# Kernel tuning notes

Measured on AMD Instinct MI355X. Metric: run time of the kernel, lower is better.

## Reference

```python
"""Hybrid parallel-branch decoder layer (Griffin-style gated merge).

One layer over all positions, causal:
  h      = RMSNorm(x)
  [attn q,k,v | z_attn | conv B,C,v | z_conv | mem q | z_mem | merge gates] = h @ w_in   (one combined input projection)
  branch A: LongNet dilated causal attention, 3 head groups with (window, dilation) = (128,1),(512,4),(2048,16),
            keys gathered by stride, QK-norm, NoPE, groups combined per head slot by softmax denominators,
            times SiLU(z_attn)
  branch B: short gated conv  B * causal_dwconv3(C * v), times SiLU(z_conv)
  branch M: 4-head cross-attention into 256 RMS-normed memory tokens, QK-norm, times SiLU(z_mem)
  each branch -> D_MODEL via its own projection, merged by per-channel sigmoid gates, then w_out, residual add.
Inputs: x (BATCH, SEQ, D_MODEL), mem (BATCH, 256, D_MODEL) plus weights. Output: (BATCH, SEQ, D_MODEL).
"""
import jax, jax.numpy as jnp
from jax import lax
import numpy as np

D_MODEL = 2048
BATCH = 16
SEQ = 2048
DEPTH = 1

HEAD_DIM = 128
ATTN_PATTERNS = ((128, 1), (512, 4), (2048, 16))
N_GROUPS = len(ATTN_PATTERNS)
HEADS_PER_GROUP = 4
ATTN_QKV = N_GROUPS * HEADS_PER_GROUP * HEAD_DIM
ATTN_OUT = HEADS_PER_GROUP * HEAD_DIM
BLK = 128
CONV_WIDTH = 1024
CONV_K = 3
MEM_LEN = 256
MEM_HEADS = 4
MEM_HEAD_DIM = 256
MEM_W = MEM_HEADS * MEM_HEAD_DIM
N_BRANCH = 3
EPS = 1e-6

SPLIT_SIZES = (ATTN_QKV, ATTN_QKV, ATTN_QKV, ATTN_OUT,
               CONV_WIDTH, CONV_WIDTH, CONV_WIDTH, CONV_WIDTH,
               MEM_W, MEM_W, N_BRANCH * D_MODEL)
IN_COLS = int(sum(SPLIT_SIZES))
SPLIT_IDX = [int(i) for i in np.cumsum(SPLIT_SIZES)[:-1]]


def rms_norm(t, g):
    tf = t.astype(jnp.float32)
    y = tf * lax.rsqrt(jnp.mean(tf * tf, axis=-1, keepdims=True) + EPS) * g.astype(jnp.float32)
    return y.astype(t.dtype)


def banded_causal_attn(q, k, v, span):
    """q,k,v: (N, L, H, E). Query i attends keys i-span..i. Returns out (N,L,H,E) f32, lse (N,L,H) f32."""
    N, L, H, E = q.shape
    nb = -(-L // BLK)
    pad = nb * BLK - L
    q = jnp.pad(q, ((0, 0), (0, pad), (0, 0), (0, 0)))
    k = jnp.pad(k, ((0, 0), (BLK, pad), (0, 0), (0, 0)))
    v = jnp.pad(v, ((0, 0), (BLK, pad), (0, 0), (0, 0)))
    qb = q.reshape(N, nb, BLK, H, E)

    def two_blocks(t):
        t = t.reshape(N, nb + 1, BLK, H, E)
        return jnp.concatenate([t[:, :-1], t[:, 1:]], axis=2)

    kb, vb = two_blocks(k), two_blocks(v)
    s = jnp.einsum('nbqhe,nbkhe->nbhqk', qb.astype(jnp.float32), kb.astype(jnp.float32)) * (E ** -0.5)
    qpos = jnp.arange(BLK)[:, None] + BLK
    kpos = jnp.arange(2 * BLK)[None, :]
    rel = qpos - kpos
    band = (rel >= 0) & (rel <= span)
    valid = (jnp.arange(nb)[:, None] * BLK + kpos - BLK) >= 0
    mask = band[None] & valid[:, None, :]
    s = jnp.where(mask[None, :, None], s, -jnp.inf)
    m = jnp.max(s, axis=-1, keepdims=True)
    p = jnp.exp(s - m)
    den = jnp.sum(p, axis=-1, keepdims=True)
    o = jnp.einsum('nbhqk,nbkhe->nbqhe', p / den, vb.astype(jnp.float32))
    lse = (m + jnp.log(den))[..., 0]
    o = o.reshape(N, nb * BLK, H, E)[:, :L]
    lse = lse.transpose(0, 1, 3, 2).reshape(N, nb * BLK, H)[:, :L]
    return o, lse


def dilated_causal_attn(q, k, v, window, dilation):
    """Query t attends t, t-d, t-2d, ..., t-window (keys gathered by stride d). q,k,v: (B,S,H,E)."""
    B, S, H, E = q.shape
    L = S // dilation

    def to_classes(t):
        return t.reshape(B, L, dilation, H, E).transpose(0, 2, 1, 3, 4).reshape(B * dilation, L, H, E)

    o, lse = banded_causal_attn(to_classes(q), to_classes(k), to_classes(v), window // dilation)
    o = o.reshape(B, dilation, L, H, E).transpose(0, 2, 1, 3, 4).reshape(B, S, H, E)
    lse = lse.reshape(B, dilation, L, H).transpose(0, 2, 1, 3).reshape(B, S, H)
    return o, lse


def setup_inputs(seed: int = 0) -> dict:
    key = jax.random.key(seed)
    ks = jax.random.split(key, 16)
    f32 = jnp.float32

    def w(k, shape, fan_in):
        return jax.random.normal(k, shape, f32) * (fan_in ** -0.5)

    def gain(k, shape):
        return 1.0 + 0.02 * jax.random.normal(k, shape, f32)

    return {
        "x": jax.random.normal(ks[0], (BATCH, SEQ, D_MODEL), f32),
        "mem": jax.random.normal(ks[1], (BATCH, MEM_LEN, D_MODEL), f32),
        "norm_g": gain(ks[2], (D_MODEL,)),
        "mem_norm_g": gain(ks[3], (D_MODEL,)),
        "w_in": w(ks[4], (D_MODEL, IN_COLS), D_MODEL),
        "attn_q_norm": gain(ks[5], (N_GROUPS, HEAD_DIM)),
        "attn_k_norm": gain(ks[6], (N_GROUPS, HEAD_DIM)),
        "conv_w": w(ks[7], (CONV_K, CONV_WIDTH), CONV_K),
        "mem_w_kv": w(ks[8], (D_MODEL, 2 * MEM_W), D_MODEL),
        "mem_q_norm": gain(ks[9], (MEM_HEAD_DIM,)),
        "mem_k_norm": gain(ks[10], (MEM_HEAD_DIM,)),
        "w_br_attn": w(ks[11], (ATTN_OUT, D_MODEL), ATTN_OUT),
        "w_br_conv": w(ks[12], (CONV_WIDTH, D_MODEL), CONV_WIDTH),
        "w_br_mem": w(ks[13], (MEM_W, D_MODEL), MEM_W),
        "w_out": w(ks[14], (D_MODEL, D_MODEL), D_MODEL),
    }


def reference(x, mem, norm_g, mem_norm_g, w_in, attn_q_norm, attn_k_norm, conv_w,
              mem_w_kv, mem_q_norm, mem_k_norm, w_br_attn, w_br_conv, w_br_mem, w_out):
    B, S, D = x.shape
    for _layer in range(DEPTH):
        h = rms_norm(x, norm_g)
        proj = jnp.einsum('bsd,dc->bsc', h, w_in)
        (q, k, v, z_attn, conv_b, conv_c, conv_v, z_conv,
         mem_q, z_mem, gates) = jnp.split(proj, SPLIT_IDX, axis=-1)

        q = q.reshape(B, S, N_GROUPS, HEADS_PER_GROUP, HEAD_DIM)
        k = k.reshape(B, S, N_GROUPS, HEADS_PER_GROUP, HEAD_DIM)
        v = v.reshape(B, S, N_GROUPS, HEADS_PER_GROUP, HEAD_DIM)
        outs, lses = [], []
        for g, (window, dilation) in enumerate(ATTN_PATTERNS):
            qg = rms_norm(q[:, :, g], attn_q_norm[g])
            kg = rms_norm(k[:, :, g], attn_k_norm[g])
            o, lse = dilated_causal_attn(qg, kg, v[:, :, g], window, dilation)
            outs.append(o)
            lses.append(lse)
        alpha = jax.nn.softmax(jnp.stack(lses, axis=0), axis=0)
        a = jnp.sum(alpha[..., None] * jnp.stack(outs, axis=0), axis=0)
        a = a.reshape(B, S, ATTN_OUT).astype(x.dtype) * jax.nn.silu(z_attn)

        u = conv_c * conv_v
        y = sum(conv_w[j] * jnp.pad(u, ((0, 0), (j, 0), (0, 0)))[:, :S] for j in range(CONV_K))
        c = conv_b * y * jax.nn.silu(z_conv)

        mh = rms_norm(mem, mem_norm_g)
        mkv = jnp.einsum('bmd,dc->bmc', mh, mem_w_kv)
        mk, mv = jnp.split(mkv, 2, axis=-1)
        M = mem.shape[1]
        mq = rms_norm(mem_q.reshape(B, S, MEM_HEADS, MEM_HEAD_DIM), mem_q_norm)
        mk = rms_norm(mk.reshape(B, M, MEM_HEADS, MEM_HEAD_DIM), mem_k_norm)
        mv = mv.reshape(B, M, MEM_HEADS, MEM_HEAD_DIM)
        ms = jnp.einsum('bshe,bmhe->bhsm', mq.astype(jnp.float32), mk.astype(jnp.float32)) * (MEM_HEAD_DIM ** -0.5)
        mp = jax.nn.softmax(ms, axis=-1)
        mo = jnp.einsum('bhsm,bmhe->bshe', mp, mv.astype(jnp.float32))
        mo = mo.reshape(B, S, MEM_W).astype(x.dtype) * jax.nn.silu(z_mem)

        gt = jax.nn.sigmoid(gates.astype(jnp.float32).reshape(B, S, N_BRANCH, D)).astype(x.dtype)
        merged = (gt[:, :, 0] * jnp.einsum('bsc,cd->bsd', a, w_br_attn)
                  + gt[:, :, 1] * jnp.einsum('bsc,cd->bsd', c, w_br_conv)
                  + gt[:, :, 2] * jnp.einsum('bsc,cd->bsd', mo, w_br_mem))
        x = x + jnp.einsum('bsd,de->bse', merged, w_out)
    return x
```

## Files before the change

### kernel.hip

```cpp
#include <hip/hip_runtime.h>
#include <hip/hip_cooperative_groups.h>
#include <cstdio>
namespace cg = cooperative_groups;

#ifndef ONE_LAUNCH
#define ONE_LAUNCH 1
#endif

#ifndef REP_MASK
#define REP_MASK 0
#endif
#define REP_BAND 1
#ifndef PG8_SP2
#define PG8_SP2 1
#endif
#define LAS __attribute__((address_space(3)))
typedef unsigned short bf16_t;
typedef short bf16x8 __attribute__((ext_vector_type(8)));
typedef short s16x4 __attribute__((ext_vector_type(4)));
typedef float f32x4 __attribute__((ext_vector_type(4)));
typedef unsigned u32x4 __attribute__((ext_vector_type(4)));
typedef unsigned u32x2 __attribute__((ext_vector_type(2)));

constexpr int DM = 2048, SEQ = 2048, NB = 16, NTOK = NB * SEQ;
constexpr int PC = 17408;
constexpr int PS = 11264;
constexpr int HT = NTOK / 2;
constexpr int C_Q = 0, C_K = 1536, C_V = 3072, C_ZA = 4608, C_CB = 5120, C_CC = 6144, C_CV = 7168, C_ZC = 8192, C_MQ = 9216, C_ZM = 10240, C_G = 11264;
constexpr int ACTW = 2560;
constexpr int LDP = 2048 + 64;
constexpr float EPSF = 1e-6f;
constexpr int NTHR = 512;
constexpr int LDS_BYTES = 149504;

constexpr size_t WS_WIN = 0;
constexpr size_t WS_WKV = WS_WIN + (size_t)PC * LDP * 2;
constexpr size_t WS_WBR = WS_WKV + (size_t)DM * DM * 2;
constexpr size_t WS_WOUT = WS_WBR + (size_t)DM * ACTW * 2;
constexpr size_t WS_MH = WS_WOUT + (size_t)DM * DM * 2;
constexpr size_t WS_MKV = WS_MH + (size_t)4096 * DM * 2;
constexpr size_t WS_PROJ = WS_MKV + (size_t)4096 * DM * 2;
constexpr size_t WS_OG = WS_PROJ + (size_t)HT * PS * 2;
constexpr size_t WS_LSE = WS_OG + (size_t)HT * 1536 * 2;
constexpr size_t WS_ACT = WS_LSE + (size_t)HT * 12 * 4;
constexpr size_t WS_GF = WS_ACT + (size_t)HT * ACTW * 2;
constexpr size_t WS_MB = WS_GF + (size_t)HT * 6144 * 2;
constexpr size_t WS_H = WS_MB + (size_t)HT * DM * 2;
constexpr size_t WS_END = WS_H + (size_t)NTOK * LDP * 2;
constexpr size_t OUT_H_OFF = (size_t)HT * DM * 4;

__device__ __forceinline__ float bflo(unsigned w) { return __uint_as_float(w << 16); }
__device__ __forceinline__ float bfhi(unsigned w) { return __uint_as_float(w & 0xffff0000u); }
typedef __bf16 bf16x2_t __attribute__((ext_vector_type(2)));
typedef float f32x2_t __attribute__((ext_vector_type(2)));
__device__ __forceinline__ unsigned cvt_pk_bf16(float lo, float hi) { f32x2_t v = {lo, hi}; bf16x2_t b = __builtin_convertvector(v, bf16x2_t); return __builtin_bit_cast(unsigned, b); }
__device__ __forceinline__ float sigmoidf_(float x) { return __builtin_amdgcn_rcpf(1.0f + __builtin_amdgcn_exp2f(x * -1.4426950408889634f)); }
__device__ __forceinline__ float siluf_(float x) { return x * __builtin_amdgcn_rcpf(1.0f + __builtin_amdgcn_exp2f(x * -1.4426950408889634f)); }

namespace pg8 {
constexpr int BM = 256, BK = 64, HALF = 128, HTB = HALF * BK * 2, STAGE_BYTES = 8 * HTB, NXCD = 8, WGM = 8;
__host__ __device__ __forceinline__ int lds_byte(int r, int c) { const int st = (r >> 4) * 2 + (c >> 5), rr = r & 15, cc = c & 31, ob = rr * 64 + cc * 2; return st * 1024 + (ob ^ (((ob >> 9) & 1) << 5)); }
__host__ __device__ __forceinline__ void stage_rc(int b, int& R, int& C) { const int st = b / 1024, sb = b % 1024, swz = sb ^ (((sb >> 9) & 1) << 5); R = (st >> 1) * 16 + swz / 64; C = (st & 1) * 32 + (swz % 64) / 2; }
__host__ __device__ __forceinline__ int perm32(int rho) { const int n = rho >> 4, i = rho & 15; return 8 * (i >> 2) + 4 * n + (i & 3); }
struct Unit { int pm, pn; };
struct Gemm { const bf16_t* A; const bf16_t* Bt; int M, N, K, lda, ldb; };
struct StaticOrder {
    int nM, nN, nwg, G, c;
    __device__ void init(int M, int N, int G_, int c_) { nM = M / BM; nN = N / BM; nwg = nM * nN; G = G_; c = c_; }
    __device__ bool next(int i, Unit& u) const {
        const long L = (long)i * G + c; if (L >= nwg) return false;
        int wgid = (int)L; { const int q = nwg / NXCD, r = nwg % NXCD, xcd = wgid % NXCD, off = wgid / NXCD; wgid = (xcd < r ? xcd * (q + 1) : r * (q + 1) + (xcd - r) * q) + off; }
        const int nig = WGM * nN, gid = wgid / nig, fm = gid * WGM, gsz = (nM - fm) < WGM ? (nM - fm) : WGM;
        u.pm = fm + ((wgid % nig) % gsz); u.pn = (wgid % nig) / gsz; return true;
    }
};

struct Epi;
template <class Epi, class Sched>
__device__ __forceinline__ void gemm_phase(LAS unsigned char* lds, const Gemm g, const Sched& S, const Epi& E, const int tid) {
    const int wid = __builtin_amdgcn_readfirstlane(tid >> 6), lane = tid & 63, wr = wid >> 2, wc = wid & 3, fr = lane & 15, fq = lane >> 4;
    const int K = g.K, nt = K / BK;
    unsigned voffA[2], voffB[2];
#pragma unroll
    for (int i = 0; i < 2; ++i) { int R, C; stage_rc(tid * 16 + i * 8192, R, C); const int Rb = 2 * (R & ~31) + (E.perm() ? perm32(R & 31) : (R & 31));
        voffA[i] = (unsigned)(R * g.lda + C) * 2u; voffB[i] = (unsigned)(Rb * g.ldb + C) * 2u; }
    const size_t kstep = (size_t)(BK * 2);
    const size_t hstepA = (size_t)HALF * g.lda * 2, hstepB = (size_t)32 * g.ldb * 2;
    const size_t tstepA = 2 * hstepA, tstepB = (size_t)BM * g.ldb * 2;
    const unsigned ldsw = (unsigned)wid * 1024u;
    const int aoff = lds_byte(wr * 64 + fr, fq * 8), boff = lds_byte(wc * 32 + fr, fq * 8);
#define PG8_SA(b, h) (((b) * 2 + (h)) * HTB)
#define PG8_SB(b, h) ((4 + (b) * 2 + (h)) * HTB)
#define PG8_STAGE(bufoff, gbase, voff) do { _Pragma("unroll") for (int _i = 0; _i < 2; ++_i) \
        __builtin_amdgcn_global_load_lds((const unsigned*)((const char*)(gbase) + (voff)[_i]), (LAS unsigned*)(lds + (bufoff) + ldsw + _i * 8192), 16, 0, 0); } while (0)
#define PG8_LDA(dst, b, h) do { _Pragma("unroll") for (int m = 0; m < 4; ++m) _Pragma("unroll") for (int k = 0; k < 2; ++k) dst[m][k] = *(const LAS bf16x8*)(lds + PG8_SA(b, h) + aoff + m * 2048 + k * 1024); } while (0)
#define PG8_LDB(dst, b, h) do { _Pragma("unroll") for (int n = 0; n < 2; ++n) _Pragma("unroll") for (int k = 0; k < 2; ++k) dst[n][k] = *(const LAS bf16x8*)(lds + PG8_SB(b, h) + boff + n * 2048 + k * 1024); } while (0)
#define PG8_MMA(ai, bj, At, Bt) do { __builtin_amdgcn_s_setprio(1); _Pragma("unroll") for (int m = 0; m < 4; ++m) _Pragma("unroll") for (int n = 0; n < 2; ++n) _Pragma("unroll") for (int k = 0; k < 2; ++k) \
        acc[ai][bj][m][n] = __builtin_amdgcn_mfma_f32_16x16x32_bf16(Bt[n][k], At[m][k], acc[ai][bj][m][n], 0, 0, 0); __builtin_amdgcn_s_setprio(0); } while (0)
#define PG8_WAIT_V(n) asm volatile("s_waitcnt vmcnt(" #n ")" ::: "memory")
#define PG8_WAIT_L(n) asm volatile("s_waitcnt lgkmcnt(" #n ")" ::: "memory")
#define PG8_BAR __builtin_amdgcn_s_barrier()
#define PG8_SCHED __builtin_amdgcn_sched_barrier(0)
    Unit cur, nxt; int ui = 0;
    if (!S.next(0, cur)) return;
    f32x4 acc[2][2][4][2];
#pragma unroll
    for (int a = 0; a < 2; ++a)
#pragma unroll
        for (int b = 0; b < 2; ++b)
#pragma unroll
            for (int m = 0; m < 4; ++m)
#pragma unroll
                for (int n = 0; n < 2; ++n) acc[a][b][m][n] = (f32x4){0.f, 0.f, 0.f, 0.f};
    bf16x8 At[4][2], B0[2][2], B1[2][2];
    const char* cA = (const char*)g.A + (size_t)cur.pm * tstepA; const char* cB = (const char*)g.Bt + (size_t)cur.pn * tstepB;
#if PG8_SP2
    PG8_STAGE(PG8_SB(0, 0), cB, voffB); PG8_STAGE(PG8_SB(0, 1), cB + hstepB, voffB); PG8_STAGE(PG8_SA(0, 0), cA, voffA); PG8_STAGE(PG8_SA(0, 1), cA + hstepA, voffA);
    if (wr == 1) PG8_BAR;
    PG8_WAIT_V(2); PG8_BAR;
    PG8_STAGE(PG8_SB(1, 0), cB + kstep, voffB); PG8_STAGE(PG8_SA(1, 0), cA + kstep, voffA); PG8_STAGE(PG8_SB(1, 1), cB + hstepB + kstep, voffB);
    PG8_WAIT_V(6); PG8_BAR;
#else
    PG8_STAGE(PG8_SB(0, 0), cB, voffB); PG8_STAGE(PG8_SA(0, 0), cA, voffA); PG8_STAGE(PG8_SB(0, 1), cB + hstepB, voffB); PG8_STAGE(PG8_SA(0, 1), cA + hstepA, voffA);
    if (wr == 1) PG8_BAR;
    PG8_WAIT_V(4); PG8_BAR;
    PG8_STAGE(PG8_SB(1, 0), cB + kstep, voffB); PG8_STAGE(PG8_SA(1, 0), cA + kstep, voffA); PG8_STAGE(PG8_SB(1, 1), cB + hstepB + kstep, voffB);
    PG8_WAIT_V(6); PG8_BAR;
#endif
    for (;;) {
        const bool has_next = S.next(ui + 1, nxt);
        const char* nA = has_next ? (const char*)g.A + (size_t)nxt.pm * tstepA : cA; const char* nB = has_next ? (const char*)g.Bt + (size_t)nxt.pn * tstepB : cB;
        for (int t = 0; t < nt; t += 2) {
            const bool last = (t == nt - 2);
            const char* a1 = cA + (size_t)(t + 1) * kstep;
            const char* a2 = last ? nA : cA + (size_t)(t + 2) * kstep; const char* b2 = last ? nB : cB + (size_t)(t + 2) * kstep;
            const char* a3 = a2 + kstep; const char* b3 = b2 + kstep;
            if (E.has_mid() && (t == 8 || t == 24)) E.mid(acc, cur, tid, t == 8 ? 0 : 1);
#if PG8_SP2
            PG8_LDB(B0, 0, 0); PG8_LDB(B1, 0, 1); PG8_SCHED; PG8_LDA(At, 0, 0); PG8_STAGE(PG8_SA(1, 1), a1 + hstepA, voffA);
            PG8_WAIT_V(8); PG8_WAIT_L(0); PG8_BAR; PG8_MMA(0, 0, At, B0); PG8_MMA(0, 1, At, B1); PG8_BAR; PG8_SCHED;
            PG8_LDA(At, 0, 1); PG8_STAGE(PG8_SB(0, 0), b2, voffB); PG8_STAGE(PG8_SB(0, 1), b2 + hstepB, voffB); PG8_STAGE(PG8_SA(0, 0), a2, voffA);
            PG8_WAIT_V(8); PG8_WAIT_L(0); PG8_BAR; PG8_MMA(1, 0, At, B0); PG8_MMA(1, 1, At, B1); PG8_BAR; PG8_SCHED;
            PG8_LDB(B0, 1, 0); PG8_LDB(B1, 1, 1); PG8_SCHED; PG8_LDA(At, 1, 0); PG8_STAGE(PG8_SA(0, 1), a2 + hstepA, voffA);
            PG8_WAIT_V(8); PG8_WAIT_L(0); PG8_BAR; PG8_MMA(0, 0, At, B0); PG8_MMA(0, 1, At, B1); PG8_BAR; PG8_SCHED;
            PG8_LDA(At, 1, 1); PG8_STAGE(PG8_SB(1, 0), b3, voffB); PG8_STAGE(PG8_SB(1, 1), b3 + hstepB, voffB); PG8_STAGE(PG8_SA(1, 0), a3, voffA);
            PG8_WAIT_V(8); PG8_WAIT_L(0); PG8_BAR; PG8_MMA(1, 0, At, B0); PG8_MMA(1, 1, At, B1); PG8_BAR; PG8_SCHED;
#else
            PG8_LDB(B0, 0, 0); PG8_SCHED; PG8_LDA(At, 0, 0); PG8_STAGE(PG8_SA(1, 1), a1 + hstepA, voffA);
            PG8_WAIT_L(8); PG8_BAR; PG8_WAIT_L(0); PG8_MMA(0, 0, At, B0); PG8_BAR; PG8_SCHED;
            PG8_LDB(B1, 0, 1); PG8_STAGE(PG8_SB(0, 0), b2, voffB);
            PG8_BAR; PG8_WAIT_L(0); PG8_MMA(0, 1, At, B1); PG8_BAR;
            PG8_LDA(At, 0, 1); PG8_STAGE(PG8_SA(0, 0), a2, voffA);
            PG8_BAR; PG8_WAIT_L(0); PG8_MMA(1, 0, At, B0); PG8_BAR; PG8_SCHED;
            PG8_STAGE(PG8_SB(0, 1), b2 + hstepB, voffB);
            PG8_WAIT_V(6); PG8_BAR; PG8_MMA(1, 1, At, B1); PG8_BAR;
            PG8_LDB(B0, 1, 0); PG8_SCHED; PG8_LDA(At, 1, 0); PG8_STAGE(PG8_SA(0, 1), a2 + hstepA, voffA);
            PG8_WAIT_L(8); PG8_BAR; PG8_WAIT_L(0); PG8_MMA(0, 0, At, B0); PG8_BAR; PG8_SCHED;
            PG8_LDB(B1, 1, 1); PG8_STAGE(PG8_SB(1, 0), b3, voffB);
            PG8_BAR; PG8_WAIT_L(0); PG8_MMA(0, 1, At, B1); PG8_BAR;
            PG8_LDA(At, 1, 1); PG8_STAGE(PG8_SA(1, 0), a3, voffA);
            PG8_BAR; PG8_WAIT_L(0); PG8_MMA(1, 0, At, B0); PG8_BAR; PG8_SCHED;
            PG8_STAGE(PG8_SB(1, 1), b3 + hstepB, voffB);
            PG8_WAIT_V(6); PG8_BAR; PG8_MMA(1, 1, At, B1); PG8_BAR;
#endif
        }
        if (wr == 0) PG8_BAR;
        E(acc, cur, wr, wc, fr, fq, tid);
        if (!has_next) break;
#pragma unroll
        for (int a = 0; a < 2; ++a)
#pragma unroll
            for (int b = 0; b < 2; ++b)
#pragma unroll
                for (int m = 0; m < 4; ++m)
#pragma unroll
                    for (int n = 0; n < 2; ++n) acc[a][b][m][n] = (f32x4){0.f, 0.f, 0.f, 0.f};
        cur = nxt; cA = nA; cB = nB; ++ui;
        if (wr == 1) PG8_BAR;
    }
    PG8_WAIT_V(0);
    PG8_BAR;
#undef PG8_SA
#undef PG8_SB
#undef PG8_STAGE
#undef PG8_LDA
#undef PG8_LDB
#undef PG8_MMA
#undef PG8_WAIT_V
#undef PG8_WAIT_L
#undef PG8_BAR
#undef PG8_SCHED
}

struct Epi {
    int kind; void* p0; const void* p1; void* p2; int ldc, gpn0;
    __device__ __forceinline__ bool perm() const { return kind != 4; }
    __device__ __forceinline__ bool has_mid() const { return kind == 5; }
    __device__ __forceinline__ void mid(f32x4 (&acc)[2][2][4][2], const Unit& u, int tid, int which) const {
        const u32x4* ga = (const u32x4*)p1 + ((size_t)(u.pm * 24 + 8 * which + u.pn) * 16) * 512 + tid; const u32x4* gb = ga + (size_t)8 * 16 * 512;
        u32x4 x[16];
#pragma unroll
// ... 198 lines not shown
    BandItem I; const int g = it >> 9, idx = it & 511, dsh = 2 * g, d = 1 << dsh, nqb = 16 >> dsh;
    I.qb = idx % nqb; int rest = idx / nqb; const int r = rest % d; rest /= d; I.h = rest & 3; const int bl = rest >> 2;
    I.g = g; I.d = d; I.row0 = (size_t)bl * SEQ + r; I.qp = PROJ + I.row0 * PS + g * 512 + I.h * 128; I.rstride = d * PS; return I;
}
__device__ __forceinline__ void attn_banded_run(LAS unsigned char* lds, const bf16_t* __restrict__ PROJ, const float* __restrict__ aqn, const float* __restrict__ akn, bf16_t* __restrict__ OG, float* __restrict__ LSE,
                                                int bx, int G_, const int tid) {
    constexpr int HD = 128; typedef AttnGeo<HD> G;
    const int w = __builtin_amdgcn_readfirstlane(tid >> 6), lane = tid & 63, lq = lane & 15, g4 = lane >> 4;
    LAS unsigned char* kl = lds; LAS unsigned char* vl = lds + 256 * G::KSTR;
    const int n = (1536 - bx + G_ - 1) / G_;
    if (n <= 0) return;
    u32x4 rk[G::NPC], rv[G::NPC], rq[G::NKS];
    { const BandItem I = band_decode(bx, PROJ); const int jb = I.qb * 128 - 128;
      issue_rows<HD>(rk, I.qp + C_K, I.rstride, jb, tid); issue_rows<HD>(rv, I.qp + C_V, I.rstride, jb, tid); issue_q<HD>(rq, I.qp + (unsigned)(I.qb * 128 + 16 * w + lq) * (unsigned)I.rstride, g4); }
    { unsigned zl = 0u; asm volatile("" : "+v"(zl));
      for (int p = tid; p < 16 * G::PPR; p += NTHR) *(LAS u32x4*)(vl + (256 + p / G::PPR) * G::VSTR + (p % G::PPR) * 16) = (u32x4){zl, zl, zl, zl}; }
#pragma unroll 1
    for (int k = 0; k < n; ++k) {
        const BandItem I = band_decode(bx + k * G_, PROJ);
        const int jbase = I.qb * 128 - 128, qi = I.qb * 128 + 16 * w + lq;
        write_k<HD>(kl, rk, jbase, akn + I.g * 128, tid);
        write_v<HD>(vl, rv, jbase, tid);
        bf16x8 qf[G::NKS];
        norm_q<HD>(qf, rq, aqn + I.g * 128, 0.08838834764831845f * 1.4426950408889634f, g4);
        __syncthreads();
        { const int kn = (k + 1 < n) ? k + 1 : k; const BandItem J = band_decode(bx + kn * G_, PROJ); const int jb = J.qb * 128 - 128;
          issue_rows<HD>(rk, J.qp + C_K, J.rstride, jb, tid); issue_rows<HD>(rv, J.qp + C_V, J.rstride, jb, tid); issue_q<HD>(rq, J.qp + (unsigned)(J.qb * 128 + 16 * w + lq) * (unsigned)J.rstride, g4); }
        f32x4 S[10];
        float NEG = -__builtin_inff(); asm volatile("" : "+v"(NEG));
#pragma unroll
        for (int t = 0; t < 9; ++t) {
            const int kt = w + t;
            if (jbase + kt * 16 >= 0) {
                f32x4 sv = (f32x4){0.f, 0.f, 0.f, 0.f};
#pragma unroll
                for (int ks = 0; ks < G::NKS; ++ks) { const bf16x8 kf = *(const LAS bf16x8*)(kl + (kt * 16 + lq) * G::KSTR + ks * 64 + g4 * 16); sv = __builtin_amdgcn_mfma_f32_16x16x32_bf16(kf, qf[ks], sv, 0, 0, 0); }
                if (t == 0) {
#pragma unroll
                    for (int r = 0; r < 4; ++r) sv[r] = (4 * g4 + r >= lq) ? sv[r] : NEG; }
                if (t == 8) {
#pragma unroll
                    for (int r = 0; r < 4; ++r) sv[r] = (4 * g4 + r <= lq) ? sv[r] : NEG; }
                S[t] = sv;
            } else S[t] = (f32x4){NEG, NEG, NEG, NEG};
        }
        S[9] = (f32x4){NEG, NEG, NEG, NEG};
        float mx = NEG;
#pragma unroll
        for (int t = 0; t < 9; ++t)
#pragma unroll
            for (int r = 0; r < 4; ++r) mx = fmaxf(mx, S[t][r]);
        mx = fmaxf(mx, __shfl_xor(mx, 16)); mx = fmaxf(mx, __shfl_xor(mx, 32));
        float l = 0.f;
#pragma unroll
        for (int t = 0; t < 10; ++t)
#pragma unroll
            for (int r = 0; r < 4; ++r) { const float pv = __builtin_amdgcn_exp2f(S[t][r] - mx); l += pv; S[t][r] = pv; }
        l += __shfl_xor(l, 16); l += __shfl_xor(l, 32);
        f32x4 O[G::NDT];
#pragma unroll
        for (int dt = 0; dt < G::NDT; ++dt) O[dt] = (f32x4){0.f, 0.f, 0.f, 0.f};
#pragma unroll
        for (int u = 0; u < 5; ++u) {
            u32x4 pw; pw.x = cvt_pk_bf16(S[2 * u][0], S[2 * u][1]); pw.y = cvt_pk_bf16(S[2 * u][2], S[2 * u][3]); pw.z = cvt_pk_bf16(S[2 * u + 1][0], S[2 * u + 1][1]); pw.w = cvt_pk_bf16(S[2 * u + 1][2], S[2 * u + 1][3]);
            const bf16x8 pb = __builtin_bit_cast(bf16x8, pw);
            const int ka = (w + 2 * u) * 16 + 4 * g4 + (lq >> 2), kb = ka + 16;
            LAS unsigned char* va = vl + ka * G::VSTR + (lane & 3) * 8; LAS unsigned char* vb = vl + kb * G::VSTR + (lane & 3) * 8;
#pragma unroll
            for (int dt = 0; dt < G::NDT; ++dt) {
                const s16x4 x = __builtin_amdgcn_ds_read_tr16_b64_v4i16((LAS s16x4*)(va + dt * 32));
                const s16x4 y = __builtin_amdgcn_ds_read_tr16_b64_v4i16((LAS s16x4*)(vb + dt * 32));
                const bf16x8 av = (bf16x8){x[0], x[1], x[2], x[3], y[0], y[1], y[2], y[3]};
                O[dt] = __builtin_amdgcn_mfma_f32_16x16x32_bf16(av, pb, O[dt], 0, 0, 0);
            }
        }
        const float inv = 1.0f / l;
        const size_t trow = I.row0 + (size_t)qi * I.d;
        bf16_t* orow = OG + trow * 1536 + I.g * 512 + I.h * 128;
#pragma unroll
        for (int dt = 0; dt < G::NDT; ++dt) { u32x2 o; o.x = cvt_pk_bf16(O[dt][0] * inv, O[dt][1] * inv); o.y = cvt_pk_bf16(O[dt][2] * inv, O[dt][3] * inv); *(u32x2*)(orow + dt * 16 + 4 * g4) = o; }
        if (g4 == 0) LSE[trow * 12 + I.g * 4 + I.h] = (mx + __builtin_amdgcn_logf(l)) * 0.6931471805599453f;
        __syncthreads();
    }
}

__device__ __forceinline__ void attn_mem_run(LAS unsigned char* lds, const bf16_t* __restrict__ PROJ, const bf16_t* __restrict__ MKV, const float* __restrict__ wq, const float* __restrict__ wk, bf16_t* __restrict__ ACT,
                                             int half, int bx, int G_, const int tid) {
    constexpr int HD = 256; typedef AttnGeo<HD> G;
    const int w = __builtin_amdgcn_readfirstlane(tid >> 6), lane = tid & 63, lq = lane & 15, g4 = lane >> 4;
    const int n = (512 - bx + G_ - 1) / G_;
    if (n <= 0) return;
#pragma unroll 1
    for (int k = 0; k < n; ++k) {
        const int idx = bx + k * G_, qb = idx & 15, h = (idx >> 4) & 3, bl = idx >> 6, b = half * 8 + bl;
        const size_t trow = (size_t)bl * SEQ + qb * 128 + 16 * w + lq;
        u32x4 rq[G::NKS];
        issue_q<HD>(rq, PROJ + trow * PS + C_MQ + h * 256, g4);
        stage_rows<HD, true>(lds, MKV + (size_t)b * 256 * DM + h * 256, DM, wk, tid);
        bf16x8 qf[G::NKS];
        norm_q<HD>(qf, rq, wq, 0.0625f * 1.4426950408889634f, g4);
        __syncthreads();
        u32x2 P[16]; float l;
        {
            f32x4 S[16];
#pragma unroll
            for (int t = 0; t < 16; ++t) {
                f32x4 sv = (f32x4){0.f, 0.f, 0.f, 0.f};
#pragma unroll
                for (int ks = 0; ks < G::NKS; ++ks) { const bf16x8 kf = *(const LAS bf16x8*)(lds + (t * 16 + lq) * G::KSTR + ks * 64 + g4 * 16); sv = __builtin_amdgcn_mfma_f32_16x16x32_bf16(kf, qf[ks], sv, 0, 0, 0); }
                S[t] = sv;
            }
            float mx = -__builtin_inff(); asm volatile("" : "+v"(mx));
#pragma unroll
            for (int t = 0; t < 16; ++t)
#pragma unroll
                for (int r = 0; r < 4; ++r) mx = fmaxf(mx, S[t][r]);
            mx = fmaxf(mx, __shfl_xor(mx, 16)); mx = fmaxf(mx, __shfl_xor(mx, 32));
            l = 0.f;
#pragma unroll
            for (int t = 0; t < 16; ++t) { const float p0 = __builtin_amdgcn_exp2f(S[t][0] - mx), p1 = __builtin_amdgcn_exp2f(S[t][1] - mx), p2 = __builtin_amdgcn_exp2f(S[t][2] - mx), p3 = __builtin_amdgcn_exp2f(S[t][3] - mx);
                l += (p0 + p1) + (p2 + p3); P[t].x = cvt_pk_bf16(p0, p1); P[t].y = cvt_pk_bf16(p2, p3); }
            l += __shfl_xor(l, 16); l += __shfl_xor(l, 32);
        }
        __syncthreads();
        stage_rows<HD, false>(lds, MKV + (size_t)b * 256 * DM + 1024 + h * 256, DM, wk, tid);
        __syncthreads();
        f32x4 O[G::NDT];
#pragma unroll
        for (int dt = 0; dt < G::NDT; ++dt) O[dt] = (f32x4){0.f, 0.f, 0.f, 0.f};
#pragma unroll
        for (int u = 0; u < 8; ++u) {
            u32x4 pw; pw.x = P[2 * u].x; pw.y = P[2 * u].y; pw.z = P[2 * u + 1].x; pw.w = P[2 * u + 1].y;
            const bf16x8 pb = __builtin_bit_cast(bf16x8, pw);
            const int ka = (2 * u) * 16 + 4 * g4 + (lq >> 2), kb = ka + 16;
            LAS unsigned char* va = lds + ka * G::VSTR + (lane & 3) * 8; LAS unsigned char* vb = lds + kb * G::VSTR + (lane & 3) * 8;
#pragma unroll
            for (int dt = 0; dt < G::NDT; ++dt) {
                const s16x4 x = __builtin_amdgcn_ds_read_tr16_b64_v4i16((LAS s16x4*)(va + dt * 32));
                const s16x4 y = __builtin_amdgcn_ds_read_tr16_b64_v4i16((LAS s16x4*)(vb + dt * 32));
                const bf16x8 av = (bf16x8){x[0], x[1], x[2], x[3], y[0], y[1], y[2], y[3]};
                O[dt] = __builtin_amdgcn_mfma_f32_16x16x32_bf16(av, pb, O[dt], 0, 0, 0);
            }
        }
        const float inv = 1.0f / l;
        const bf16_t* zrow = PROJ + trow * PS + C_ZM + h * 256; bf16_t* arow = ACT + trow * ACTW + 1536 + h * 256;
#pragma unroll
        for (int dt = 0; dt < G::NDT; ++dt) { const u32x2 z = *(const u32x2*)(zrow + dt * 16 + 4 * g4);
            u32x2 o; o.x = cvt_pk_bf16(O[dt][0] * inv * siluf_(bflo(z.x)), O[dt][1] * inv * siluf_(bfhi(z.x))); o.y = cvt_pk_bf16(O[dt][2] * inv * siluf_(bflo(z.y)), O[dt][3] * inv * siluf_(bfhi(z.y)));
            *(u32x2*)(arow + dt * 16 + 4 * g4) = o; }
        __syncthreads();
    }
}

struct Args { const float* in[15]; float* out; unsigned char* ws; int lo, hi; };
enum { I_X = 0, I_MEM, I_NG, I_MNG, I_WIN, I_AQN, I_AKN, I_CW, I_WKV, I_MQN, I_MKN, I_WBA, I_WBC, I_WBM, I_WOUT };
constexpr int NPHASE = 10;

__global__ void __launch_bounds__(NTHR, 2) mega(Args a) {
    extern __shared__ __attribute__((aligned(16))) unsigned char lds_raw[];
    LAS unsigned char* lds = (LAS unsigned char*)lds_raw;
    const int G = gridDim.x, bx = blockIdx.x, wave_s = __builtin_amdgcn_readfirstlane((int)threadIdx.x >> 6);
    unsigned char* ws = a.ws;
    bf16_t* WIN = (bf16_t*)(ws + WS_WIN); bf16_t* WKV = (bf16_t*)(ws + WS_WKV); bf16_t* WBR = (bf16_t*)(ws + WS_WBR); bf16_t* WOUT = (bf16_t*)(ws + WS_WOUT);
    bf16_t* MH = (bf16_t*)(ws + WS_MH); bf16_t* MKV = (bf16_t*)(ws + WS_MKV); bf16_t* PROJ = (bf16_t*)(ws + WS_PROJ); bf16_t* OG = (bf16_t*)(ws + WS_OG);
    float* LSE = (float*)(ws + WS_LSE); bf16_t* ACT = (bf16_t*)(ws + WS_ACT); u32x4* GF = (u32x4*)(ws + WS_GF); bf16_t* MB = (bf16_t*)(ws + WS_MB);
    bf16_t* H = (bf16_t*)(ws + WS_H);

    for (int ph = a.lo; ph < a.hi; ++ph) {
        unsigned ones = ~0u; asm volatile("" : "+s"(ones));
        int tid = wave_s * 64 + (int)__builtin_amdgcn_mbcnt_hi(ones, __builtin_amdgcn_mbcnt_lo(ones, 0u)); asm volatile("" : "+v"(tid));
        const int lane = tid & 63, wave = tid >> 6;
        if (ph == 0) {
            rmsnorm_rows(a.in[I_X], a.in[I_NG], H, LDP, NTOK, bx * 8 + wave, G * 8, lane);
            rmsnorm_rows(a.in[I_MEM], a.in[I_MNG], MH, DM, 4096, bx * 8 + wave, G * 8, lane);
            constexpr int T0 = 32 * 136, T1 = T0 + 512, T2 = T1 + 128, T3 = T2 + 256, T4 = T3 + 256, T5 = T4 + 512;
            auto job = [&](int t) {
                TJob J; int ti;
                if (t < T0) { J.src = a.in[I_WIN]; J.C = PC; J.dst = WIN; J.ld = LDP; J.koff = 0; ti = t; }
                else if (t < T1) { J.src = a.in[I_WKV]; J.C = DM; J.dst = WKV; J.ld = DM; J.koff = 0; ti = t - T0; }
                else if (t < T2) { J.src = a.in[I_WBA]; J.C = DM; J.dst = WBR; J.ld = ACTW; J.koff = 0; ti = t - T1; }
                else if (t < T3) { J.src = a.in[I_WBC]; J.C = DM; J.dst = WBR; J.ld = ACTW; J.koff = 512; ti = t - T2; }
                else if (t < T4) { J.src = a.in[I_WBM]; J.C = DM; J.dst = WBR; J.ld = ACTW; J.koff = 1536; ti = t - T3; }
                else { J.src = a.in[I_WOUT]; J.C = DM; J.dst = WOUT; J.ld = DM; J.koff = 0; ti = t - T4; }
                const int nct = J.C / 128; J.r0 = (ti / nct) * 64; J.c0 = (ti % nct) * 128; return J;
            };
            if (bx < T5) {
                float4 v[4]; TJob J = job(bx); tile_load(v, J, tid);
#pragma unroll 1
                for (int t = bx; t < T5; t += G) {
                    float4 vn[4]; const int tn = (t + G < T5) ? t + G : t; const TJob Jn = job(tn); tile_load(vn, Jn, tid);
                    tile_store((LAS float*)lds, v, J, tid);
                    J = Jn;
#pragma unroll
                    for (int p = 0; p < 4; ++p) v[p] = vn[p];
                }
            }
        } else if (ph == 1 || ph == 5 || ph == 4 || ph == 8 || ph == 9) {
#ifdef PROBE_NOEPI
            const int nj = (ph == 1 || ph == 5) ? 3 : 1, njr = nj;
#else
            const int nj = (ph == 1 || ph == 5) ? 2 : 1, njr = ((REP_MASK >> ph) & 1) ? 2 * nj : nj;
#endif
#pragma unroll 1
            for (int jr = 0; jr < njr; ++jr) {
                const int j = jr >= nj ? jr - nj : jr;
                pg8::Gemm g; pg8::Epi E;
                if (ph == 4 || ph == 8) {
                    g = pg8::Gemm{ACT, WBR, HT, DM, ACTW, ACTW, ACTW}; E = pg8::Epi{5, MB, GF, nullptr, DM, 1 << 20};
                } else if (ph == 1 && j == 0) {
                    g = pg8::Gemm{MH, WKV, 4096, DM, DM, DM, DM}; E = pg8::Epi{0, MKV, nullptr, nullptr, DM, 1 << 20};
                } else if ((ph == 5 && j == 0) || ph == 9) {
                    const size_t ro = (ph == 9) ? (size_t)HT * DM : 0;
                    g = pg8::Gemm{MB, WOUT, HT, DM, DM, DM, DM}; E = pg8::Epi{4, a.out + ro, a.in[I_X] + ro, nullptr, DM, 1 << 20};
                } else {
                    const int half = (ph == 1) ? 0 : 1;
                    g = pg8::Gemm{H + (size_t)half * HT * LDP, WIN, HT, PC, DM, LDP, LDP}; E = pg8::Epi{0, PROJ, nullptr, GF, PS, PS / 256};
                    if (j == 2) E.kind = 9;
                }
                pg8::StaticOrder S; S.init(g.M, g.N, G, bx);
                pg8::gemm_phase(lds, g, S, E, tid);
            }
        } else if (ph == 2 || ph == 6) {
            const int half = (ph == 2) ? 0 : 1;
#pragma unroll 1
            for (int rep = 0; rep < REP_BAND; ++rep)
            attn_banded_run(lds, PROJ, a.in[I_AQN], a.in[I_AKN], OG, LSE, bx, G, tid);
            attn_mem_run(lds, PROJ, MKV, a.in[I_MQN], a.in[I_MKN], ACT, half, bx, G, tid);
        } else if (ph == 3 || ph == 7) {
            const int gt = bx * NTHR + tid, nth = G * NTHR;
            for (int idx = gt; idx < HT * 64; idx += nth) {
                const int row = idx >> 6, c8 = (idx & 63) * 8, h = c8 >> 7;
                const float l0 = LSE[(size_t)row * 12 + h], l1 = LSE[(size_t)row * 12 + 4 + h], l2 = LSE[(size_t)row * 12 + 8 + h];
                const float m = fmaxf(l0, fmaxf(l1, l2)); float w0 = __expf(l0 - m), w1 = __expf(l1 - m), w2 = __expf(l2 - m); const float inv = 1.0f / (w0 + w1 + w2); w0 *= inv; w1 *= inv; w2 *= inv;
                const u32x4 o0 = *(const u32x4*)(OG + (size_t)row * 1536 + c8), o1 = *(const u32x4*)(OG + (size_t)row * 1536 + 512 + c8), o2 = *(const u32x4*)(OG + (size_t)row * 1536 + 1024 + c8);
                const u32x4 z = *(const u32x4*)(PROJ + (size_t)row * PS + C_ZA + c8);
                u32x4 o;
#define CMB(k) o.k = cvt_pk_bf16((w0 * bflo(o0.k) + w1 * bflo(o1.k) + w2 * bflo(o2.k)) * siluf_(bflo(z.k)), (w0 * bfhi(o0.k) + w1 * bfhi(o1.k) + w2 * bfhi(o2.k)) * siluf_(bfhi(z.k)))
                CMB(x); CMB(y); CMB(z); CMB(w);
#undef CMB
                *(u32x4*)(ACT + (size_t)row * ACTW + c8) = o;
            }
            const float* cw = a.in[I_CW];
            for (int idx = gt; idx < HT * 128; idx += nth) {
                const int row = idx >> 7, c8 = (idx & 127) * 8, t = row & (SEQ - 1);
                const bf16_t* pr = PROJ + (size_t)row * PS;
                unsigned zl = 0u; asm volatile("" : "+v"(zl)); const u32x4 z4 = (u32x4){zl, zl, zl, zl};
                const u32x4 c0 = *(const u32x4*)(pr + C_CC + c8), v0 = *(const u32x4*)(pr + C_CV + c8);
                const u32x4 c1 = t >= 1 ? *(const u32x4*)(pr - PS + C_CC + c8) : z4, v1 = t >= 1 ? *(const u32x4*)(pr - PS + C_CV + c8) : z4;
                const u32x4 c2 = t >= 2 ? *(const u32x4*)(pr - 2 * PS + C_CC + c8) : z4, v2 = t >= 2 ? *(const u32x4*)(pr - 2 * PS + C_CV + c8) : z4;
                const u32x4 bb = *(const u32x4*)(pr + C_CB + c8), zz = *(const u32x4*)(pr + C_ZC + c8);
                const float4 wa0 = *(const float4*)(cw + c8), wb0 = *(const float4*)(cw + c8 + 4), wa1 = *(const float4*)(cw + 1024 + c8), wb1 = *(const float4*)(cw + 1024 + c8 + 4), wa2 = *(const float4*)(cw + 2048 + c8), wb2 = *(const float4*)(cw + 2048 + c8 + 4);
                u32x4 o;
#define CV1(f, k, W0, W1, W2) ((W0 * (f(c0.k) * f(v0.k)) + W1 * (f(c1.k) * f(v1.k)) + W2 * (f(c2.k) * f(v2.k))) * f(bb.k) * siluf_(f(zz.k)))
                o.x = cvt_pk_bf16(CV1(bflo, x, wa0.x, wa1.x, wa2.x), CV1(bfhi, x, wa0.y, wa1.y, wa2.y));
                o.y = cvt_pk_bf16(CV1(bflo, y, wa0.z, wa1.z, wa2.z), CV1(bfhi, y, wa0.w, wa1.w, wa2.w));
                o.z = cvt_pk_bf16(CV1(bflo, z, wb0.x, wb1.x, wb2.x), CV1(bfhi, z, wb0.y, wb1.y, wb2.y));
                o.w = cvt_pk_bf16(CV1(bflo, w, wb0.z, wb1.z, wb2.z), CV1(bfhi, w, wb0.w, wb1.w, wb2.w));
#undef CV1
                *(u32x4*)(ACT + (size_t)row * ACTW + 512 + c8) = o;
            }
        }
        if (ph + 1 < a.hi) cg::this_grid().sync();
    }
}

extern "C" void kernel_launch(void* const* d_in, const int* in_sizes, int n_in, void* d_out, int out_size, void* d_ws, size_t ws_size, hipStream_t stream) {
    static int grid = 0;
    if (grid == 0) {
        if (n_in != 15 || ws_size < WS_END) { fprintf(stderr, "kernel_launch: unexpected inputs (n_in %d, ws %zu < %zu)\n", n_in, ws_size, (size_t)WS_END); grid = -1; return; }
        int dev = 0, cus = 0, per_cu = 0;
        hipGetDevice(&dev); hipDeviceGetAttribute(&cus, hipDeviceAttributeMultiprocessorCount, dev);
        if (hipFuncSetAttribute((const void*)mega, hipFuncAttributeMaxDynamicSharedMemorySize, LDS_BYTES) != hipSuccess) { fprintf(stderr, "kernel_launch: hipFuncSetAttribute failed\n"); grid = -1; return; }
        hipOccupancyMaxActiveBlocksPerMultiprocessor(&per_cu, (const void*)mega, NTHR, LDS_BYTES);
        if (per_cu < 1) per_cu = 1;
        grid = cus * 1;
        (void)hipGetLastError();
    }
    if (grid < 0) return;
    Args a{};
    for (int i = 0; i < 15; ++i) a.in[i] = (const float*)d_in[i];
    a.out = (float*)d_out; a.ws = (unsigned char*)d_ws;
#if ONE_LAUNCH
    a.lo = 0; a.hi = NPHASE;
    void* args[] = {&a};
    hipError_t e = hipLaunchCooperativeKernel((const void*)mega, dim3(grid), dim3(NTHR), args, LDS_BYTES, stream);
    if (e != hipSuccess) fprintf(stderr, "cooperative launch failed: %s (grid %d)\n", hipGetErrorString(e), grid);
#else
    for (int ph = 0; ph < NPHASE; ++ph) { a.lo = ph; a.hi = ph + 1; hipLaunchKernelGGL(mega, dim3(grid), dim3(NTHR), LDS_BYTES, stream, a); }
#endif
}
```

Measured before the change: 3.342 ms.

## Replace cooperative grid sync with hierarchical per-XCD atomic barrier

Introduces a custom two-level grid barrier: blocks first count arrivals per XCD (read via the hardware XCC id register), then one leader per XCD joins a top-level counter, and release happens through per-XCD generation words. This replaces cg::this_grid().sync() for every phase after the first, aiming to cut barrier latency and cross-die atomic traffic. It adds a host memset of the barrier region on each launch, spin-timeout escape logic, and reloads kernel args from the kernarg segment each phase to ease register pressure. Repetition/probe macros are added but left at 1.

New measurement: 3.132 ms. 6.3% less time.

```diff
diff --git a/kernel.hip b/kernel.hip
--- a/kernel.hip
+++ b/kernel.hip
@@ -11,6 +11,9 @@
 #define REP_MASK 0
 #endif
 #define REP_BAND 1
+#define REP_MEM 1
+#define REP_PREP 1
+#define EXTRA_SYNCS 0
 #ifndef PG8_SP2
 #define PG8_SP2 1
 #endif
@@ -46,7 +49,8 @@
 constexpr size_t WS_GF = WS_ACT + (size_t)HT * ACTW * 2;
 constexpr size_t WS_MB = WS_GF + (size_t)HT * 6144 * 2;
 constexpr size_t WS_H = WS_MB + (size_t)HT * DM * 2;
-constexpr size_t WS_END = WS_H + (size_t)NTOK * LDP * 2;
+constexpr size_t WS_BAR = WS_H + (size_t)NTOK * LDP * 2;
+constexpr size_t WS_END = WS_BAR + 16384;
 constexpr size_t OUT_H_OFF = (size_t)HT * DM * 4;
 
 __device__ __forceinline__ float bflo(unsigned w) { return __uint_as_float(w << 16); }
@@ -551,6 +555,61 @@
     }
 }
 
+#define XB_TMO      128
+#define XB_XCNT(j)  (256  + 64 * (j))
+#define XB_XSUB(j)  (1280 + 64 * (j))
+#define XB_XGEN(j)  (2304 + 64 * (j))
+#define XB_TOP      3328
+#define XB_TOPGEN   3392
+#define XCD_BAR_WORDS 3456
+#define XB_SPIN_CAP (1u << 22)
+__device__ __forceinline__ unsigned xb_ld(unsigned* p)              { return __hip_atomic_load(p, __ATOMIC_RELAXED, __HIP_MEMORY_SCOPE_AGENT); }
+__device__ __forceinline__ unsigned xb_add(unsigned* p, unsigned v) { return __hip_atomic_fetch_add(p, v, __ATOMIC_RELAXED, __HIP_MEMORY_SCOPE_AGENT); }
+__device__ __forceinline__ unsigned xb_xcc_id() { return (unsigned)__builtin_amdgcn_s_getreg((3 << 11) | 20) & 0xFu; }
+#define XB_SPIN(cond, bar) do { unsigned _sp = 0; while (cond) { __builtin_amdgcn_s_sleep(1); \
+    if ((++_sp & 255u) == 0u) { if (xb_ld(&(bar)[XB_TMO])) break; if (_sp > XB_SPIN_CAP) { atomicAdd(&(bar)[XB_TMO], 1u); break; } } } } while (0)
+__device__ __forceinline__ void xcd_barrier_complete(unsigned* bar, unsigned x, unsigned& nloc, unsigned& nx) {
+    const unsigned G = gridDim.x;
+    unsigned sum, cnt, mine, sp = 0u;
+    for (;;) {
+        sum = 0u; cnt = 0u; mine = 0u;
+#pragma unroll
+        for (unsigned j = 0; j < 16; ++j) { const unsigned c = xb_ld(&bar[XB_XCNT(j)]); sum += c; cnt += (c > 0u) ? 1u : 0u; mine = (j == x) ? c : mine; }
+        if (sum == G) break;
+        __builtin_amdgcn_s_sleep(1);
+        if ((++sp & 255u) == 0u) { if (xb_ld(&bar[XB_TMO])) break; if (sp > XB_SPIN_CAP) { atomicAdd(&bar[XB_TMO], 1u); break; } }
+    }
+    nloc = mine > 0u ? mine : 1u; nx = cnt > 0u ? cnt : 1u;
+}
+__device__ __forceinline__ void xcd_barrier(unsigned* bar, volatile LAS unsigned* st, bool leader_thread) {
+    asm volatile("s_waitcnt vmcnt(0)" ::: "memory");
+    __syncthreads();
+    if (leader_thread) {
+        const unsigned x = xb_xcc_id();
+        __builtin_amdgcn_s_waitcnt(0);
+        unsigned nloc = st[0], nx = st[1];
+        if (nloc == 0u) { xcd_barrier_complete(bar, x, nloc, nx); st[0] = nloc; st[1] = nx; }
+        const unsigned old = xb_add(&bar[XB_XSUB(x)], 1u);
+        const unsigned gen = old / nloc;
+        if (old + 1u == (gen + 1u) * nloc) {
+            __builtin_amdgcn_fence(__ATOMIC_RELEASE, "agent");
+            asm volatile("s_waitcnt vmcnt(0)" ::: "memory");
+            const unsigned og = xb_add(&bar[XB_TOP], 1u);
+            const unsigned tg = og / nx;
+            if (og + 1u == (tg + 1u) * nx) xb_add(&bar[XB_TOPGEN], 1u);
+            else XB_SPIN(xb_ld(&bar[XB_TOPGEN]) == tg, bar);
+            __builtin_amdgcn_fence(__ATOMIC_ACQUIRE, "agent");
+            xb_add(&bar[XB_XGEN(x)], 1u);
+            asm volatile("s_waitcnt vmcnt(0)" ::: "memory");
+        } else {
+            XB_SPIN(xb_ld(&bar[XB_XGEN(x)]) == gen, bar);
+            __builtin_amdgcn_fence(__ATOMIC_ACQUIRE, "agent");
+            asm volatile("s_waitcnt vmcnt(0)" ::: "memory");
+        }
+    }
+    __syncthreads();
+}
+
 struct Args { const float* in[15]; float* out; unsigned char* ws; int lo, hi; };
 enum { I_X = 0, I_MEM, I_NG, I_MNG, I_WIN, I_AQN, I_AKN, I_CW, I_WKV, I_MQN, I_MKN, I_WBA, I_WBC, I_WBM, I_WOUT };
 constexpr int NPHASE = 10;
@@ -559,28 +618,37 @@
     extern __shared__ __attribute__((aligned(16))) unsigned char lds_raw[];
     LAS unsigned char* lds = (LAS unsigned char*)lds_raw;
     const int G = gridDim.x, bx = blockIdx.x, wave_s = __builtin_amdgcn_readfirstlane((int)threadIdx.x >> 6);
-    unsigned char* ws = a.ws;
-    bf16_t* WIN = (bf16_t*)(ws + WS_WIN); bf16_t* WKV = (bf16_t*)(ws + WS_WKV); bf16_t* WBR = (bf16_t*)(ws + WS_WBR); bf16_t* WOUT = (bf16_t*)(ws + WS_WOUT);
-    bf16_t* MH = (bf16_t*)(ws + WS_MH); bf16_t* MKV = (bf16_t*)(ws + WS_MKV); bf16_t* PROJ = (bf16_t*)(ws + WS_PROJ); bf16_t* OG = (bf16_t*)(ws + WS_OG);
-    float* LSE = (float*)(ws + WS_LSE); bf16_t* ACT = (bf16_t*)(ws + WS_ACT); u32x4* GF = (u32x4*)(ws + WS_GF); bf16_t* MB = (bf16_t*)(ws + WS_MB);
-    bf16_t* H = (bf16_t*)(ws + WS_H);
-
-    for (int ph = a.lo; ph < a.hi; ++ph) {
+    typedef const __attribute__((address_space(4))) Args* KArgs;
+    const int ph_lo = a.lo, ph_hi = a.hi;
+    volatile LAS unsigned* xst = (volatile LAS unsigned*)(lds + LDS_BYTES - 16);
+    if (ph_hi - ph_lo > 1) {
+        if (threadIdx.x == 0) { xst[0] = 0u; xst[1] = 0u; (void)xb_add(&((unsigned*)(a.ws + WS_BAR))[XB_XCNT(xb_xcc_id())], 1u); }
+        __syncthreads();
+    }
+    for (int ph = ph_lo; ph < ph_hi; ++ph) {
+        KArgs A = (KArgs)__builtin_amdgcn_kernarg_segment_ptr(); asm volatile("" : "+s"(A));
+        unsigned char* ws = A->ws;
+        bf16_t* WIN = (bf16_t*)(ws + WS_WIN); bf16_t* WKV = (bf16_t*)(ws + WS_WKV); bf16_t* WBR = (bf16_t*)(ws + WS_WBR); bf16_t* WOUT = (bf16_t*)(ws + WS_WOUT);
+        bf16_t* MH = (bf16_t*)(ws + WS_MH); bf16_t* MKV = (bf16_t*)(ws + WS_MKV); bf16_t* PROJ = (bf16_t*)(ws + WS_PROJ); bf16_t* OG = (bf16_t*)(ws + WS_OG);
+        float* LSE = (float*)(ws + WS_LSE); bf16_t* ACT = (bf16_t*)(ws + WS_ACT); u32x4* GF = (u32x4*)(ws + WS_GF); bf16_t* MB = (bf16_t*)(ws + WS_MB);
+        bf16_t* H = (bf16_t*)(ws + WS_H);
         unsigned ones = ~0u; asm volatile("" : "+s"(ones));
         int tid = wave_s * 64 + (int)__builtin_amdgcn_mbcnt_hi(ones, __builtin_amdgcn_mbcnt_lo(ones, 0u)); asm volatile("" : "+v"(tid));
         const int lane = tid & 63, wave = tid >> 6;
         if (ph == 0) {
-            rmsnorm_rows(a.in[I_X], a.in[I_NG], H, LDP, NTOK, bx * 8 + wave, G * 8, lane);
-            rmsnorm_rows(a.in[I_MEM], a.in[I_MNG], MH, DM, 4096, bx * 8 + wave, G * 8, lane);
+#pragma unroll 1
+            for (int rep = 0; rep < REP_PREP; ++rep) {
+            rmsnorm_rows(A->in[I_X], A->in[I_NG], H, LDP, NTOK, bx * 8 + wave, G * 8, lane);
+            rmsnorm_rows(A->in[I_MEM], A->in[I_MNG], MH, DM, 4096, bx * 8 + wave, G * 8, lane);
             constexpr int T0 = 32 * 136, T1 = T0 + 512, T2 = T1 + 128, T3 = T2 + 256, T4 = T3 + 256, T5 = T4 + 512;
             auto job = [&](int t) {
                 TJob J; int ti;
-                if (t < T0) { J.src = a.in[I_WIN]; J.C = PC; J.dst = WIN; J.ld = LDP; J.koff = 0; ti = t; }
-                else if (t < T1) { J.src = a.in[I_WKV]; J.C = DM; J.dst = WKV; J.ld = DM; J.koff = 0; ti = t - T0; }
-                else if (t < T2) { J.src = a.in[I_WBA]; J.C = DM; J.dst = WBR; J.ld = ACTW; J.koff = 0; ti = t - T1; }
-                else if (t < T3) { J.src = a.in[I_WBC]; J.C = DM; J.dst = WBR; J.ld = ACTW; J.koff = 512; ti = t - T2; }
-                else if (t < T4) { J.src = a.in[I_WBM]; J.C = DM; J.dst = WBR; J.ld = ACTW; J.koff = 1536; ti = t - T3; }
-                else { J.src = a.in[I_WOUT]; J.C = DM; J.dst = WOUT; J.ld = DM; J.koff = 0; ti = t - T4; }
+                if (t < T0) { J.src = A->in[I_WIN]; J.C = PC; J.dst = WIN; J.ld = LDP; J.koff = 0; ti = t; }
+                else if (t < T1) { J.src = A->in[I_WKV]; J.C = DM; J.dst = WKV; J.ld = DM; J.koff = 0; ti = t - T0; }
+                else if (t < T2) { J.src = A->in[I_WBA]; J.C = DM; J.dst = WBR; J.ld = ACTW; J.koff = 0; ti = t - T1; }
+                else if (t < T3) { J.src = A->in[I_WBC]; J.C = DM; J.dst = WBR; J.ld = ACTW; J.koff = 512; ti = t - T2; }
+                else if (t < T4) { J.src = A->in[I_WBM]; J.C = DM; J.dst = WBR; J.ld = ACTW; J.koff = 1536; ti = t - T3; }
+                else { J.src = A->in[I_WOUT]; J.C = DM; J.dst = WOUT; J.ld = DM; J.koff = 0; ti = t - T4; }
                 const int nct = J.C / 128; J.r0 = (ti / nct) * 64; J.c0 = (ti % nct) * 128; return J;
             };
             if (bx < T5) {
@@ -593,6 +661,7 @@
 #pragma unroll
                     for (int p = 0; p < 4; ++p) v[p] = vn[p];
                 }
+            }
             }
         } else if (ph == 1 || ph == 5 || ph == 4 || ph == 8 || ph == 9) {
 #ifdef PROBE_NOEPI
@@ -610,21 +679,25 @@
                     g = pg8::Gemm{MH, WKV, 4096, DM, DM, DM, DM}; E = pg8::Epi{0, MKV, nullptr, nullptr, DM, 1 << 20};
                 } else if ((ph == 5 && j == 0) || ph == 9) {
                     const size_t ro = (ph == 9) ? (size_t)HT * DM : 0;
-                    g = pg8::Gemm{MB, WOUT, HT, DM, DM, DM, DM}; E = pg8::Epi{4, a.out + ro, a.in[I_X] + ro, nullptr, DM, 1 << 20};
+                    g = pg8::Gemm{MB, WOUT, HT, DM, DM, DM, DM}; E = pg8::Epi{4, A->out + ro, A->in[I_X] + ro, nullptr, DM, 1 << 20};
                 } else {
                     const int half = (ph == 1) ? 0 : 1;
                     g = pg8::Gemm{H + (size_t)half * HT * LDP, WIN, HT, PC, DM, LDP, LDP}; E = pg8::Epi{0, PROJ, nullptr, GF, PS, PS / 256};
                     if (j == 2) E.kind = 9;
                 }
                 pg8::StaticOrder S; S.init(g.M, g.N, G, bx);
-                pg8::gemm_phase(lds, g, S, E, tid);
+                unsigned ones2 = ~0u; asm volatile("" : "+s"(ones2));
+                int tidj = wave_s * 64 + (int)__builtin_amdgcn_mbcnt_hi(ones2, __builtin_amdgcn_mbcnt_lo(ones2, 0u)); asm volatile("" : "+v"(tidj));
+                pg8::gemm_phase(lds, g, S, E, tidj);
             }
         } else if (ph == 2 || ph == 6) {
             const int half = (ph == 2) ? 0 : 1;
 #pragma unroll 1
             for (int rep = 0; rep < REP_BAND; ++rep)
-            attn_banded_run(lds, PROJ, a.in[I_AQN], a.in[I_AKN], OG, LSE, bx, G, tid);
-            attn_mem_run(lds, PROJ, MKV, a.in[I_MQN], a.in[I_MKN], ACT, half, bx, G, tid);
+            attn_banded_run(lds, PROJ, A->in[I_AQN], A->in[I_AKN], OG, LSE, bx, G, tid);
+#pragma unroll 1
+            for (int rep = 0; rep < REP_MEM; ++rep)
+            attn_mem_run(lds, PROJ, MKV, A->in[I_MQN], A->in[I_MKN], ACT, half, bx, G, tid);
         } else if (ph == 3 || ph == 7) {
             const int gt = bx * NTHR + tid, nth = G * NTHR;
             for (int idx = gt; idx < HT * 64; idx += nth) {
@@ -639,7 +712,7 @@
 #undef CMB
                 *(u32x4*)(ACT + (size_t)row * ACTW + c8) = o;
             }
-            const float* cw = a.in[I_CW];
+            const float* cw = A->in[I_CW];
             for (int idx = gt; idx < HT * 128; idx += nth) {
                 const int row = idx >> 7, c8 = (idx & 127) * 8, t = row & (SEQ - 1);
                 const bf16_t* pr = PROJ + (size_t)row * PS;
@@ -659,7 +732,11 @@
                 *(u32x4*)(ACT + (size_t)row * ACTW + 512 + c8) = o;
             }
         }
-        if (ph + 1 < a.hi) cg::this_grid().sync();
+        if (ph + 1 < ph_hi) {
+            if (ph == 0) cg::this_grid().sync();
+            else xcd_barrier((unsigned*)(A->ws + WS_BAR), xst, tid == 0);
+        }
+        if (ph == 0 && ph_hi - ph_lo > 1) { for (int e = 0; e < EXTRA_SYNCS; ++e) cg::this_grid().sync(); }
     }
 }
 
@@ -680,6 +757,7 @@
     for (int i = 0; i < 15; ++i) a.in[i] = (const float*)d_in[i];
     a.out = (float*)d_out; a.ws = (unsigned char*)d_ws;
 #if ONE_LAUNCH
+    (void)hipMemsetAsync((unsigned char*)d_ws + WS_BAR, 0, 16384, stream);
     a.lo = 0; a.hi = NPHASE;
     void* args[] = {&a};
     hipError_t e = hipLaunchCooperativeKernel((const void*)mega, dim3(grid), dim3(NTHR), args, LDS_BYTES, stream);
```
